# Optimization experiments

Hardware: AMD Instinct MI355X
Metric: run time of the kernel (lower is better)

## Reference

```python
import jax, jax.numpy as jnp
from jax import lax
import numpy as np

D_MODEL = 2048
BATCH = 4
SEQ = 4096
DEPTH = 1

HEAD_DIM = 128
Q_BLOCK = 128
A_Q_HEADS = 8
A_KV_HEADS = 2
A_REP = A_Q_HEADS // A_KV_HEADS
ROPE_THETA = 10000.0
ROPE_AXIS_DIM = HEAD_DIM // 2
GRID_W = 64
B_WINDOWS = (128, 512, 2048)
B_DILATIONS = (1, 4, 16)
B_GROUPS = 3
B_HEADS_PER_GROUP = 4
B_HEADS = B_GROUPS * B_HEADS_PER_GROUP
B_SIDE = B_WINDOWS[0] // (2 * B_DILATIONS[0])
A_Q_W = A_Q_HEADS * HEAD_DIM
A_KV_W = A_KV_HEADS * HEAD_DIM
B_W = B_HEADS * HEAD_DIM
IN_WIDTHS = (A_Q_W, A_KV_W, A_KV_W, B_W, B_W, B_W, D_MODEL, D_MODEL)
IN_TOTAL = A_Q_W + 2 * A_KV_W + 3 * B_W + 2 * D_MODEL
A_OUT_W = A_Q_W
B_OUT_W = B_HEADS_PER_GROUP * HEAD_DIM
FFN_HIDDEN = -(-8 * D_MODEL // (3 * 256)) * 256
ALPHA = (2.0 * DEPTH) ** 0.25
BETA = (8.0 * DEPTH) ** -0.25
RMS_EPS = 1e-6
LN_EPS = 1e-5


def _layer_norm(x, g, b):
    x32 = x.astype(jnp.float32)
    mu = jnp.mean(x32, axis=-1, keepdims=True)
    var = jnp.mean(jnp.square(x32 - mu), axis=-1, keepdims=True)
    y = (x32 - mu) * lax.rsqrt(var + LN_EPS) * g.astype(jnp.float32) + b.astype(jnp.float32)
    return y.astype(x.dtype)


def _rms_norm(x, g):
    x32 = x.astype(jnp.float32)
    y = x32 * lax.rsqrt(jnp.mean(jnp.square(x32), axis=-1, keepdims=True) + RMS_EPS)
    return (y * g.astype(jnp.float32)).astype(x.dtype)


def _axial_rope_tables(seq_len):
    rows = seq_len // GRID_W
    row_id = jnp.broadcast_to(jnp.arange(rows)[:, None], (rows, GRID_W)).reshape(-1)
    col_id = jnp.broadcast_to(jnp.arange(GRID_W)[None, :], (rows, GRID_W)).reshape(-1)
    n_freq = ROPE_AXIS_DIM // 2
    freqs = ROPE_THETA ** (-jnp.arange(n_freq, dtype=jnp.float32) / n_freq)
    ang_r = row_id.astype(jnp.float32)[:, None] * freqs[None, :]
    ang_c = col_id.astype(jnp.float32)[:, None] * freqs[None, :]
    return (jnp.cos(ang_r), jnp.sin(ang_r), jnp.cos(ang_c), jnp.sin(ang_c))


def _rotate_half(xh, cos, sin):
    x1, x2 = jnp.split(xh, 2, axis=-1)
    c = cos[None, :, None, :]
    s = sin[None, :, None, :]
    return jnp.concatenate([x1 * c - x2 * s, x2 * c + x1 * s], axis=-1)


def _apply_axial_rope(x, tabs):
    cos_r, sin_r, cos_c, sin_c = tabs
    xr = _rotate_half(x[..., :ROPE_AXIS_DIM], cos_r, sin_r)
    xc = _rotate_half(x[..., ROPE_AXIS_DIM:], cos_c, sin_c)
    return jnp.concatenate([xr, xc], axis=-1).astype(x.dtype)


def _gqa_blocks(q, k, v):
    bsz, seq_len = q.shape[0], q.shape[1]
    nb = seq_len // Q_BLOCK
    qb = q.reshape(bsz, nb, Q_BLOCK, A_KV_HEADS, A_REP, HEAD_DIM).swapaxes(0, 1)

    def one_block(qblk):
        s = jnp.einsum('bqgrd,bkgd->bgrqk', qblk, k, preferred_element_type=jnp.float32)
        p = jax.nn.softmax(s, axis=-1)
        return jnp.einsum('bgrqk,bkgd->bqgrd', p.astype(v.dtype), v)

    o = lax.map(one_block, qb)
    return o.swapaxes(0, 1).reshape(bsz, seq_len, A_OUT_W)


def _dilated_offsets():
    side = jnp.arange(-B_SIDE, B_SIDE + 1, dtype=jnp.int32)
    return jnp.stack([dil * side for dil in B_DILATIONS], axis=0)


def _alibi_slopes():
    i = jnp.arange(1, B_HEADS + 1, dtype=jnp.float32)
    return (2.0 ** (-8.0 * i / B_HEADS)).reshape(B_GROUPS, B_HEADS_PER_GROUP)


def _dilated_window_attention(q, k, v):
    bsz, seq_len = q.shape[0], q.shape[1]
    nb = seq_len // Q_BLOCK
    offs = _dilated_offsets()
    bias = -_alibi_slopes()[:, :, None] * jnp.abs(offs).astype(jnp.float32)[:, None, :]
    g_idx = jnp.arange(B_GROUPS)[None, :, None]

    def one_block(n):
        t = n * Q_BLOCK + jnp.arange(Q_BLOCK)
        pos = t[:, None, None] + offs[None, :, :]
        valid = (pos >= 0) & (pos < seq_len)
        pos_c = jnp.clip(pos, 0, seq_len - 1)
        qblk = lax.dynamic_slice_in_dim(q, n * Q_BLOCK, Q_BLOCK, axis=1)
        ks = k[:, pos_c, g_idx]
        vs = v[:, pos_c, g_idx]
        s = jnp.einsum('bqghd,bqgjhd->bqghj', qblk, ks, preferred_element_type=jnp.float32) + bias
        s = jnp.where(valid[None, :, :, None, :], s, -jnp.inf)
        lse = jax.nn.logsumexp(s, axis=-1, keepdims=True)
        p = jnp.exp(s - lse)
        o = jnp.einsum('bqghj,bqgjhd->bqghd', p.astype(v.dtype), vs)
        w = jax.nn.softmax(lse[..., 0], axis=2)
        return jnp.einsum('bqgh,bqghd->bqhd', w.astype(o.dtype), o)

    o = lax.map(one_block, jnp.arange(nb))
    return o.swapaxes(0, 1).reshape(bsz, seq_len, B_OUT_W)


def _hybrid_layer(x, w_in, b_gate, q_norm_a, k_norm_a, w_proj_a, w_proj_b, w_out,
                  ln1_g, ln1_b, w_ffn_gate, w_ffn_up, w_ffn_down, ln2_g, ln2_b, rope_tabs):
    bsz, seq_len, _ = x.shape
    scale = HEAD_DIM ** -0.5
    split_pts = [int(p) for p in np.cumsum(IN_WIDTHS)[:-1]]
    qa, ka, va, qb, kb, vb, ga, gb = jnp.split(x @ w_in, split_pts, axis=-1)
    qa = _apply_axial_rope(_rms_norm(qa.reshape(bsz, seq_len, A_Q_HEADS, HEAD_DIM), q_norm_a), rope_tabs)
    ka = _apply_axial_rope(_rms_norm(ka.reshape(bsz, seq_len, A_KV_HEADS, HEAD_DIM), k_norm_a), rope_tabs)
    va = va.reshape(bsz, seq_len, A_KV_HEADS, HEAD_DIM)
    out_a = _gqa_blocks(qa * scale, ka, va)
    shp = (bsz, seq_len, B_GROUPS, B_HEADS_PER_GROUP, HEAD_DIM)
    out_b = _dilated_window_attention(qb.reshape(shp) * scale, kb.reshape(shp), vb.reshape(shp))
    gate_a = jax.nn.sigmoid(ga + b_gate[0])
    gate_b = jax.nn.sigmoid(gb + b_gate[1])
    mixed = (gate_a * (out_a @ w_proj_a) + gate_b * (out_b @ w_proj_b)) @ w_out
    x = _layer_norm(ALPHA * x + mixed, ln1_g, ln1_b)
    h = jax.nn.silu(x @ w_ffn_gate) * (x @ w_ffn_up)
    x = _layer_norm(ALPHA * x + h @ w_ffn_down, ln2_g, ln2_b)
    return x


def setup_inputs(seed: int = 0) -> dict:
    key = jax.random.key(seed)
    ks = jax.random.split(key, 16)
    f32 = jnp.float32

    def nrm(k, shape, fan_in, s=1.0):
        return jax.random.normal(k, shape, f32) * (s * fan_in ** -0.5)

    col_scale = jnp.concatenate([jnp.full((w,), sc, f32) for w, sc in
                                 zip(IN_WIDTHS, (1.0, 1.0, BETA, 1.0, 1.0, BETA, 1.0, 1.0))])
    return {
        'x': jax.random.normal(ks[0], (BATCH, SEQ, D_MODEL), f32),
        'w_in': nrm(ks[1], (DEPTH, D_MODEL, IN_TOTAL), D_MODEL) * col_scale,
        'b_gate': 0.02 * jax.random.normal(ks[2], (DEPTH, 2, D_MODEL), f32),
        'q_norm_a': 1.0 + 0.02 * jax.random.normal(ks[3], (DEPTH, HEAD_DIM), f32),
        'k_norm_a': 1.0 + 0.02 * jax.random.normal(ks[4], (DEPTH, HEAD_DIM), f32),
        'w_proj_a': nrm(ks[5], (DEPTH, A_OUT_W, D_MODEL), A_OUT_W, BETA),
        'w_proj_b': nrm(ks[6], (DEPTH, B_OUT_W, D_MODEL), B_OUT_W, BETA),
        'w_out': nrm(ks[7], (DEPTH, D_MODEL, D_MODEL), D_MODEL, BETA),
        'ln1_g': 1.0 + 0.02 * jax.random.normal(ks[8], (DEPTH, D_MODEL), f32),
        'ln1_b': 0.02 * jax.random.normal(ks[9], (DEPTH, D_MODEL), f32),
        'w_ffn_gate': nrm(ks[10], (DEPTH, D_MODEL, FFN_HIDDEN), D_MODEL),
        'w_ffn_up': nrm(ks[11], (DEPTH, D_MODEL, FFN_HIDDEN), D_MODEL),
        'w_ffn_down': nrm(ks[12], (DEPTH, FFN_HIDDEN, D_MODEL), FFN_HIDDEN, BETA),
        'ln2_g': 1.0 + 0.02 * jax.random.normal(ks[13], (DEPTH, D_MODEL), f32),
        'ln2_b': 0.02 * jax.random.normal(ks[14], (DEPTH, D_MODEL), f32),
    }


def reference(x, w_in, b_gate, q_norm_a, k_norm_a, w_proj_a, w_proj_b, w_out,
              ln1_g, ln1_b, w_ffn_gate, w_ffn_up, w_ffn_down, ln2_g, ln2_b):
    rope_tabs = _axial_rope_tables(x.shape[1])
    for l in range(DEPTH):
        x = _hybrid_layer(x, w_in[l], b_gate[l], q_norm_a[l], k_norm_a[l], w_proj_a[l], w_proj_b[l],
                          w_out[l], ln1_g[l], ln1_b[l], w_ffn_gate[l], w_ffn_up[l], w_ffn_down[l],
                          ln2_g[l], ln2_b[l], rope_tabs)
    return x
```

## Files before the change

kernel.hip:

```cpp
#include <hip/hip_runtime.h>
#include <hip/hip_bf16.h>
#include <hip/hip_cooperative_groups.h>
#include <cstdio>
#include <cstdint>
#include <cmath>
namespace cg = cooperative_groups;
namespace pg8 {
#define PG8_LAS __attribute__((address_space(3)))
typedef unsigned short bf16_t;
typedef short bf16x8 __attribute__((ext_vector_type(8)));
typedef float f32x4 __attribute__((ext_vector_type(4)));
typedef unsigned u32x4 __attribute__((ext_vector_type(4)));
constexpr int BM = 256, BK = 64, HALF = 128, HTB = HALF * BK * 2  , STAGE_BYTES = 8 * HTB, NXCD = 8, WGM = 8;

__host__ __device__ __forceinline__ int lds_byte(int r, int c) { const int st = (r >> 4) * 2 + (c >> 5), rr = r & 15, cc = c & 31, ob = rr * 64 + cc * 2; return st * 1024 + (ob ^ (((ob >> 9) & 1) << 5)); }
__host__ __device__ __forceinline__ void stage_rc(int b, int& R, int& C) { const int st = b / 1024, sb = b % 1024, swz = sb ^ (((sb >> 9) & 1) << 5); R = (st >> 1) * 16 + swz / 64; C = (st & 1) * 32 + (swz % 64) / 2; }
__host__ __device__ __forceinline__ int perm32(int rho) { const int n = rho >> 4, i = rho & 15; return 8 * (i >> 2) + 4 * n + (i & 3); }

struct Unit { int pm, pn; };
struct Gemm { const bf16_t* A; const bf16_t* Bt; int M, N, K; };

struct StaticOrder {
    int nM, nN, nwg, G, c;
    __host__ __device__ void init(int M, int N, int G_, int c_) { nM = M / BM; nN = N / BM; nwg = nM * nN; G = G_; c = c_; }
// ... 259 lines not shown
using bf16 = __hip_bfloat16;
constexpr int D = 128, NW = 8, QBLK = 32, KVBLK = 64;
constexpr float SCALE = 0.088388347648318440f;
constexpr float THR = 8.f;
constexpr float LOG2E = 1.4426950408889634f;
constexpr size_t SHM_V = KVBLK * D * 2, SHM_K = KVBLK * D * 2, SHM_ATTN = 2 * SHM_V + 2 * SHM_K + NW * 64 * 4;
using bf16x8 = __attribute__((ext_vector_type(8))) short;
using s16x4  = __attribute__((ext_vector_type(4))) short;
using f32x16 = __attribute__((ext_vector_type(16))) float;
using u32x4  = __attribute__((ext_vector_type(4))) unsigned;
#define KSWZ(row, colB) ((row) * 256 + ((colB) ^ (((row) & 7) << 4)))
#define SBAR() __builtin_amdgcn_sched_barrier(0)
__device__ __forceinline__ int crow(int r, int hi) { return (r & 3) + 8 * (r >> 2) + 4 * hi; }
__device__ __forceinline__ unsigned cvtpk(float lo, float hi) { return pg8::cvt_pk_bf16(lo, hi); }
__device__ __forceinline__ void partialSM(f32x16& p0, f32x16& p1, float& m_reg, float& mn, float& alpha) {
  constexpr float C = SCALE * LOG2E;
  float pmax = p0[0]; for (int r = 1; r < 16; ++r) pmax = fmaxf(pmax, p0[r]); for (int r = 0; r < 16; ++r) pmax = fmaxf(pmax, p1[r]);
  { auto rr = __builtin_amdgcn_permlane32_swap(__float_as_uint(pmax), __float_as_uint(pmax), false, false);
    pmax = fmaxf(__uint_as_float(rr[0]), __uint_as_float(rr[1])); }
  if (__builtin_expect(__all(pmax - m_reg <= THR / SCALE), 1)) { mn = m_reg; alpha = 1.f; }
  else { mn = fmaxf(m_reg, pmax); alpha = __builtin_amdgcn_exp2f((m_reg - mn) * C); m_reg = mn; }
  float mnC = -mn * C;
  for (int r = 0; r < 16; ++r) p0[r] = fmaf(p0[r], C, mnC); for (int r = 0; r < 16; ++r) p1[r] = fmaf(p1[r], C, mnC);
  for (int r = 0; r < 16; ++r) p0[r] = __builtin_amdgcn_exp2f(p0[r]);
}
__device__ __forceinline__ void partialSM_win(f32x16& p0, f32x16& p1, float& m_reg, float& mn, float& alpha, float ef, float slope2) {
  constexpr float C = SCALE * LOG2E;
#pragma unroll
  for (int r = 0; r < 16; ++r) { const float o0 = (float)((r & 3) + 8 * (r >> 2));
    const float d0 = fabsf(ef + o0), d1 = fabsf(ef + (o0 + 32.f));
    const float t0 = fmaf(p0[r], C, -slope2 * d0), t1 = fmaf(p1[r], C, -slope2 * d1);
    p0[r] = d0 > 64.5f ? -1e30f : t0; p1[r] = d1 > 64.5f ? -1e30f : t1; }
  float pmax = p0[0]; for (int r = 1; r < 16; ++r) pmax = fmaxf(pmax, p0[r]); for (int r = 0; r < 16; ++r) pmax = fmaxf(pmax, p1[r]);
  { auto rr = __builtin_amdgcn_permlane32_swap(__float_as_uint(pmax), __float_as_uint(pmax), false, false);
    pmax = fmaxf(__uint_as_float(rr[0]), __uint_as_float(rr[1])); }
  if (__builtin_expect(__all(pmax - m_reg <= THR * LOG2E), 1)) { mn = m_reg; alpha = 1.f; }
  else { mn = fmaxf(m_reg, pmax); alpha = __builtin_amdgcn_exp2f(m_reg - mn); m_reg = mn; }
  for (int r = 0; r < 16; ++r) p0[r] = p0[r] - mn; for (int r = 0; r < 16; ++r) p1[r] = p1[r] - mn;
  for (int r = 0; r < 16; ++r) p0[r] = __builtin_amdgcn_exp2f(p0[r]);
}
__device__ __forceinline__ void finishSM(f32x16& p0, f32x16& p1, float alpha, float& l_reg, bf16x8& pa0, bf16x8& pa1, bf16x8& pa2, bf16x8& pa3) {
  for (int r = 0; r < 16; ++r) p1[r] = __builtin_amdgcn_exp2f(p1[r]);
  float ps = 0; for (int r = 0; r < 16; ++r) ps += p0[r]; for (int r = 0; r < 16; ++r) ps += p1[r];
  { auto rr = __builtin_amdgcn_permlane32_swap(__float_as_uint(ps), __float_as_uint(ps), false, false);
    ps = __uint_as_float(rr[0]) + __uint_as_float(rr[1]); }
  l_reg = l_reg * alpha + ps;
#define PK4(P, BASE, OUT) do { unsigned a0 = cvtpk(P[BASE + 0], P[BASE + 1]), a1 = cvtpk(P[BASE + 2], P[BASE + 3]);   \
    unsigned b0 = cvtpk(P[BASE + 4], P[BASE + 5]), b1 = cvtpk(P[BASE + 6], P[BASE + 7]);                              \
    auto r0 = __builtin_amdgcn_permlane32_swap(a0, b0, false, false); auto r1 = __builtin_amdgcn_permlane32_swap(a1, b1, false, false); \
    u32x4 w = {r0[0], r1[0], r0[1], r1[1]}; OUT = *reinterpret_cast<bf16x8*>(&w); } while (0)
  PK4(p0, 0, pa0); PK4(p0, 8, pa1); PK4(p1, 0, pa2); PK4(p1, 8, pa3);
#undef PK4
}
__device__ __forceinline__ void qkt(f32x16& p0, f32x16& p1, const bf16* Ks, const bf16x8* qr, int r32, int hi) {
  p0 = f32x16{}; p1 = f32x16{};
  for (int d0 = 0; d0 < 8; ++d0) { int cb = (d0 * 16 + hi * 8) * 2;
    bf16x8 b0 = *reinterpret_cast<const bf16x8*>((const char*)Ks + KSWZ(r32, cb));
    bf16x8 b1 = *reinterpret_cast<const bf16x8*>((const char*)Ks + KSWZ(32 + r32, cb));
    p0 = __builtin_amdgcn_mfma_f32_32x32x16_bf16(b0, qr[d0], p0, 0, 0, 0);
    p1 = __builtin_amdgcn_mfma_f32_32x32x16_bf16(b1, qr[d0], p1, 0, 0, 0); }
}
__device__ __forceinline__ int v_st(int k, int c) { const int kk = (k & ~0xC) | ((k & 4) << 1) | ((k & 8) >> 1); return ((kk >> 3) * 4 + (c >> 5)) * 512 + ((kk & 7) * 32 + (c & 31)) * 2; }
__device__ __forceinline__ int v_rd_base(int lane) { return ((lane & 3) << 3) | (((lane >> 2) & 3) << 6) | (((lane >> 4) & 1) << 5) | (((lane >> 5) & 1) << 8); }
constexpr int v_rd_off(int d0, int ks, int half) { return d0 * 512 + ks * 4096 + half * 2048; }
template <int OFF> __device__ __forceinline__ s16x4 tr_read(int vb) {
  s16x4 r; asm volatile("ds_read_b64_tr_b16 %0, %1 offset:%2" : "=&v"(r) : "v"(vb), "i"(OFF) : "memory"); return r;
}
template <int D0> __device__ __forceinline__ void pv_one(f32x16& od, int vb, bf16x8 pa0, bf16x8 pa1, bf16x8 pa2, bf16x8 pa3) {
  const s16x4 l0 = tr_read<v_rd_off(D0, 0, 0)>(vb), h0 = tr_read<v_rd_off(D0, 0, 1)>(vb), l1 = tr_read<v_rd_off(D0, 1, 0)>(vb), h1 = tr_read<v_rd_off(D0, 1, 1)>(vb);
  const s16x4 l2 = tr_read<v_rd_off(D0, 2, 0)>(vb), h2 = tr_read<v_rd_off(D0, 2, 1)>(vb), l3 = tr_read<v_rd_off(D0, 3, 0)>(vb), h3 = tr_read<v_rd_off(D0, 3, 1)>(vb);
  asm volatile("s_waitcnt lgkmcnt(0)" ::: "memory"); SBAR();
#define PK(L, H) (bf16x8){L[0], L[1], L[2], L[3], H[0], H[1], H[2], H[3]}
  od = __builtin_amdgcn_mfma_f32_32x32x16_bf16(pa0, PK(l0, h0), od, 0, 0, 0);
  od = __builtin_amdgcn_mfma_f32_32x32x16_bf16(pa1, PK(l1, h1), od, 0, 0, 0);
  od = __builtin_amdgcn_mfma_f32_32x32x16_bf16(pa2, PK(l2, h2), od, 0, 0, 0);
  od = __builtin_amdgcn_mfma_f32_32x32x16_bf16(pa3, PK(l3, h3), od, 0, 0, 0);
#undef PK
}
__device__ __forceinline__ void pv_d0(f32x16* o, int vb, bf16x8 pa0, bf16x8 pa1, bf16x8 pa2, bf16x8 pa3) {
  pv_one<0>(o[0], vb, pa0, pa1, pa2, pa3); pv_one<1>(o[1], vb, pa0, pa1, pa2, pa3); pv_one<2>(o[2], vb, pa0, pa1, pa2, pa3); pv_one<3>(o[3], vb, pa0, pa1, pa2, pa3);
}

template <bool WIN>
__device__ __forceinline__ void attn_unit(const bf16* __restrict__ Qb, long ldq, const bf16* __restrict__ Kh, const bf16* __restrict__ Vh, long ldk,
                                          bf16* __restrict__ Ob, long ldo, int NT, char* lds, int e0, float slope2, float* __restrict__ lse_out, long ldl, const int tid) {
  const int wid = tid >> 6, lane = tid & 63, r32 = lane & 31, hi = lane >> 5;
  bf16* V_lds = (bf16*)lds; bf16* K_lds = (bf16*)(lds + 2 * SHM_V);
  float* ws = (float*)(lds + 2 * SHM_V + 2 * SHM_K) + wid * 64; float* li_l = ws; float* al_l = ws + 32;
  float m_reg = WIN ? -1e20f : -1e30f, l_reg = 0; f32x16 o[4] = {}; bf16x8 qr[8];
  const bf16* Qw = Qb + (long)(wid * QBLK + r32) * ldq + hi * 8;
#pragma unroll
  for (int d0 = 0; d0 < 8; ++d0) qr[d0] = *reinterpret_cast<const bf16x8*>(Qw + d0 * 16);
  const int sr = tid >> 4, sc = (tid & 15) * 8, vst0 = v_st(sr, sc), vst1 = v_st(32 + sr, sc);
  const int vb0 = (int)(uintptr_t)V_lds + v_rd_base(lane);
  float ef = (float)(e0 + 4 * hi - (wid * QBLK + r32));
  struct { bf16x8 vs0, vs1, ks0, ks1; } sr_[2];
  const unsigned voff0 = (unsigned)(sr * (int)ldk + sc) * 2u, voff1 = voff0 + (unsigned)(32 * (int)ldk) * 2u;
#define SLOAD(i, k0) do { const char* vt_ = (const char*)Vh + (size_t)(k0) * (size_t)ldk * 2; const char* kt_ = (const char*)Kh + (size_t)(k0) * (size_t)ldk * 2; \
    sr_[i].vs0 = *reinterpret_cast<const bf16x8*>(vt_ + voff0); sr_[i].vs1 = *reinterpret_cast<const bf16x8*>(vt_ + voff1); \
    sr_[i].ks0 = *reinterpret_cast<const bf16x8*>(kt_ + voff0); sr_[i].ks1 = *reinterpret_cast<const bf16x8*>(kt_ + voff1); } while (0)
#define SWRITE(b, i) do { *(bf16x8*)((char*)V_lds + (b) * SHM_V + vst0) = sr_[i].vs0;          \
    *(bf16x8*)((char*)V_lds + (b) * SHM_V + vst1) = sr_[i].vs1; int kc = sc * 2;               \
    *(bf16x8*)((char*)K_lds + (b) * SHM_K + KSWZ(sr, kc)) = sr_[i].ks0;                       \
    *(bf16x8*)((char*)K_lds + (b) * SHM_K + KSWZ(32 + sr, kc)) = sr_[i].ks1; } while (0)
#define SWAIT() do { asm volatile("s_waitcnt vmcnt(4)" ::: "memory"); } while (0)
#define RESC(a) do { if (__any((a) < 1.f)) { if (hi == 0) al_l[r32] = (a); asm volatile("s_waitcnt lgkmcnt(0)" ::: "memory"); \
    for (int d = 0; d < 4; ++d) for (int r = 0; r < 16; ++r) o[d][r] *= al_l[crow(r, hi)]; } } while (0)
#define PSM(P0, P1, MN, AL) do { if constexpr (WIN) { partialSM_win(P0, P1, m_reg, MN, AL, ef, slope2); ef += 64.f; } else partialSM(P0, P1, m_reg, MN, AL); } while (0)
  f32x16 pA0, pA1, pB0, pB1; float mnA, mnB, alA, alB; bf16x8 pa0, pa1, pa2, pa3;
  constexpr int SE = 0, SO = 1;
  SLOAD(SE, 0); asm volatile("s_waitcnt vmcnt(0)" ::: "memory"); SWRITE(0, SE); __syncthreads();
  qkt(pA0, pA1, K_lds, qr, r32, hi); PSM(pA0, pA1, mnA, alA);
  SLOAD(SO, KVBLK); if (2 < NT) SLOAD(SE, 2 * KVBLK);
  SWAIT(); SWRITE(1, SO); __syncthreads();
  for (int j = 1; j + 1 < NT; j += 2) {
    SBAR(); qkt(pB0, pB1, (bf16*)((char*)K_lds + SHM_K), qr, r32, hi);
    finishSM(pA0, pA1, alA, l_reg, pa0, pa1, pa2, pa3); SBAR();
    SLOAD(SO, (j + 2) * KVBLK); SBAR();
    pv_d0(o, vb0, pa0, pa1, pa2, pa3); PSM(pB0, pB1, mnB, alB);
    __syncthreads(); SWAIT(); SWRITE(0, SE);
    RESC(alB); __syncthreads();
    SBAR(); qkt(pA0, pA1, K_lds, qr, r32, hi);
    finishSM(pB0, pB1, alB, l_reg, pa0, pa1, pa2, pa3); SBAR();
    if (j + 3 < NT) SLOAD(SE, (j + 3) * KVBLK); SBAR();
    pv_d0(o, vb0 + (int)SHM_V, pa0, pa1, pa2, pa3); PSM(pA0, pA1, mnA, alA);
    __syncthreads(); SWAIT(); SWRITE(1, SO);
    RESC(alA); __syncthreads();
  }
  SBAR(); qkt(pB0, pB1, (bf16*)((char*)K_lds + SHM_K), qr, r32, hi);
  finishSM(pA0, pA1, alA, l_reg, pa0, pa1, pa2, pa3); SBAR();
  pv_d0(o, vb0, pa0, pa1, pa2, pa3); PSM(pB0, pB1, mnB, alB);
  __syncthreads(); RESC(alB);
  finishSM(pB0, pB1, alB, l_reg, pa0, pa1, pa2, pa3); SBAR();
  pv_d0(o, vb0 + (int)SHM_V, pa0, pa1, pa2, pa3);
  if (hi == 0) li_l[r32] = l_reg; asm volatile("s_waitcnt lgkmcnt(0)" ::: "memory");
  if constexpr (WIN) { if (hi == 0) lse_out[(long)(wid * QBLK + r32) * ldl] = (m_reg + __builtin_amdgcn_logf(l_reg)) * 0.6931471805599453f; }
  float rli[16];
#pragma unroll
  for (int r = 0; r < 16; ++r) rli[r] = __builtin_amdgcn_rcpf(li_l[crow(r, hi)]);
  bf16* Ow = Ob + (long)(wid * QBLK) * ldo;
#pragma unroll
  for (int r = 0; r < 16; ++r) { int orow = crow(r, hi);
    for (int d0 = 0; d0 < 4; ++d0) Ow[(long)orow * ldo + d0 * 32 + r32] = __float2bfloat16(o[d0][r] * rli[r]); }
#undef SLOAD
#undef SWRITE
#undef SWAIT
#undef RESC
#undef PSM
}
#undef KSWZ
#undef SBAR
}
#define LAS __attribute__((address_space(3)))
typedef unsigned short bf16u;
typedef unsigned v4u __attribute__((ext_vector_type(4)));
typedef unsigned v2u __attribute__((ext_vector_type(2)));
typedef float f32x4 __attribute__((ext_vector_type(4)));

constexpr int M = 16384, DM = 2048, SEQ = 4096, NIN = 10240, NQKV = 6144, NGATE = 4096, FF = 5632;
constexpr float ALPHA = 1.189207115002721f;
constexpr float RMS_EPS = 1e-6f, LN_EPS = 1e-5f;
constexpr int NTHR = 512, NWAVES = 8;
constexpr int LDS_BYTES = 131072 + 2048;

constexpr size_t MiB = 1u << 20;
constexpr size_t WS_WGU = 1 * MiB, WS_WDN = 45 * MiB, WS_WOUT = 67 * MiB, WS_WPA = 75 * MiB, WS_WPB = 79 * MiB;
constexpr size_t WS_WIN = 81 * MiB, WS_XB = 121 * MiB, WS_QKV = 185 * MiB, WS_G = 377 * MiB, WS_END = 505 * MiB;
constexpr size_t WS_OA = 81 * MiB, WS_OBP = 113 * MiB, WS_LSE = 161 * MiB, WS_OB = 162 * MiB;
constexpr size_t WS_MP = 185 * MiB, WS_X1B = 249 * MiB, WS_H = 313 * MiB;

struct Params {
    const float *x, *w_in, *b_gate, *qn, *kn, *wpa, *wpb, *wout, *ln1g, *ln1b, *wg, *wu, *wd, *ln2g, *ln2b;
    float* out; unsigned char* ws;
};

__device__ __forceinline__ unsigned f2bf(float f) { unsigned u = __builtin_bit_cast(unsigned, f); return (u + 0x7fffu + ((u >> 16) & 1u)) >> 16; }
__device__ __forceinline__ unsigned pk2(float lo, float hi) { return f2bf(lo) | (f2bf(hi) << 16); }
__device__ __forceinline__ float bf2f(unsigned short h) { return __uint_as_float((unsigned)h << 16); }
__device__ __forceinline__ float wave_sum(float v) {
#pragma unroll
    for (int o = 1; o < 64; o <<= 1) v += __shfl_xor(v, o);
    return v;
}

__device__ __forceinline__ void transpose_item(const float* W, int K, int N, bf16u* WT, int k0, int n0, int drow0, LAS float* scr, int lane) {
#pragma unroll 8
    for (int i = 0; i < 32; ++i) { const int kk = 2 * i + (lane >> 5); scr[kk * 33 + (lane & 31)] = W[(size_t)(k0 + kk) * N + n0 + (lane & 31)]; }
    asm volatile("s_waitcnt lgkmcnt(0)" ::: "memory");
    const int c = lane & 7;
#pragma unroll
    for (int j = 0; j < 4; ++j) { const int n = (lane >> 3) + 8 * j; const LAS float* s = scr + (8 * c) * 33 + n;
        v4u o; o.x = pk2(s[0 * 33], s[1 * 33]); o.y = pk2(s[2 * 33], s[3 * 33]); o.z = pk2(s[4 * 33], s[5 * 33]); o.w = pk2(s[6 * 33], s[7 * 33]);
        *(v4u*)(WT + (size_t)(drow0 + n) * K + k0 + 8 * c) = o; }
    asm volatile("s_waitcnt lgkmcnt(0)" ::: "memory");
}

__device__ __forceinline__ void ln_row(const float* src, const float* g, const float* b, float* dst, bf16u* dstb, int lane) {
    const f32x4* xr = (const f32x4*)src + lane;
    f32x4 v[8]; float s = 0.f;
#pragma unroll
    for (int j = 0; j < 8; ++j) { v[j] = xr[64 * j]; s += (v[j].x + v[j].y) + (v[j].z + v[j].w); }
    const float mean = wave_sum(s) * (1.f / DM); float s2 = 0.f;
#pragma unroll
    for (int j = 0; j < 8; ++j) { v[j] = v[j] - mean; s2 += (v[j].x * v[j].x + v[j].y * v[j].y) + (v[j].z * v[j].z + v[j].w * v[j].w); }
    const float rstd = 1.f / sqrtf(wave_sum(s2) * (1.f / DM) + LN_EPS);
    f32x4* o4 = (f32x4*)dst + lane;
#pragma unroll
    for (int j = 0; j < 8; ++j) { const f32x4 gg = ((const f32x4*)g)[64 * j + lane], bb = ((const f32x4*)b)[64 * j + lane];
        const f32x4 y = v[j] * rstd * gg + bb; o4[64 * j] = y;
        if (dstb) { v2u w; w.x = pk2(y.x, y.y); w.y = pk2(y.z, y.w); ((v2u*)dstb)[64 * j + lane] = w; } }
}

__global__ void __launch_bounds__(NTHR, 2) mega_fwd(Params p) {
    extern __shared__ __attribute__((aligned(16))) unsigned char lds[];
    cg::grid_group grid = cg::this_grid();
    const int wave = __builtin_amdgcn_readfirstlane((int)threadIdx.x >> 6);
#define FRESH_LANE(L) int L; asm volatile("v_mbcnt_lo_u32_b32 %0, -1, 0\n\tv_mbcnt_hi_u32_b32 %0, -1, %0" : "=v"(L))
    const int G = gridDim.x, bx = blockIdx.x;
    const int vcu = (G % 8 == 0) ? (bx % 8) * (G / 8) + bx / 8 : bx;
    const int gw = vcu * NWAVES + wave, NGW = G * NWAVES;
    unsigned char* ws = p.ws;
    bf16u* WGU = (bf16u*)(ws + WS_WGU); bf16u* WDN = (bf16u*)(ws + WS_WDN); bf16u* WOUT = (bf16u*)(ws + WS_WOUT);
    bf16u* WPA = (bf16u*)(ws + WS_WPA); bf16u* WPB = (bf16u*)(ws + WS_WPB); bf16u* WINT = (bf16u*)(ws + WS_WIN);
    bf16u* XB = (bf16u*)(ws + WS_XB); bf16u* QKV = (bf16u*)(ws + WS_QKV); bf16u* GB = (bf16u*)(ws + WS_G);
    bf16u* OA = (bf16u*)(ws + WS_OA); bf16u* OBP = (bf16u*)(ws + WS_OBP); float* LSE = (float*)(ws + WS_LSE); bf16u* OB = (bf16u*)(ws + WS_OB);
    bf16u* MP = (bf16u*)(ws + WS_MP); bf16u* X1B = (bf16u*)(ws + WS_X1B); bf16u* HB = (bf16u*)(ws + WS_H);
    LAS unsigned char* ldsl = (LAS unsigned char*)lds;

    {
        FRESH_LANE(lane); const int tid = wave * 64 + lane;
        LAS float* scr = (LAS float*)(ldsl + wave * 8704);
        constexpr int I_IN = 32 * 320, I_G = 32 * 176, I_U = I_G, I_D = 88 * 64, I_O = 32 * 64, I_PA = 16 * 64, I_PB = 8 * 64;
        constexpr int NITEMS = I_IN + I_G + I_U + I_D + I_O + I_PA + I_PB;
        for (int it = gw; it < NITEMS; it += NGW) {
            int r = it;
            if (r < I_IN) { const int kb = r / 320, nb = r % 320; transpose_item(p.w_in, 2048, NIN, WINT, 64 * kb, 32 * nb, 32 * nb, scr, lane); continue; } r -= I_IN;
            if (r < I_G) { const int kb = r / 176, nb = r % 176, n0 = 32 * nb; transpose_item(p.wg, 2048, FF, WGU, 64 * kb, n0, 256 * (n0 >> 7) + (n0 & 127), scr, lane); continue; } r -= I_G;
            if (r < I_U) { const int kb = r / 176, nb = r % 176, n0 = 32 * nb; transpose_item(p.wu, 2048, FF, WGU, 64 * kb, n0, 256 * (n0 >> 7) + 128 + (n0 & 127), scr, lane); continue; } r -= I_U;
            if (r < I_D) { const int kb = r / 64, nb = r % 64; transpose_item(p.wd, FF, 2048, WDN, 64 * kb, 32 * nb, 32 * nb, scr, lane); continue; } r -= I_D;
            if (r < I_O) { const int kb = r / 64, nb = r % 64; transpose_item(p.wout, 2048, 2048, WOUT, 64 * kb, 32 * nb, 32 * nb, scr, lane); continue; } r -= I_O;
            if (r < I_PA) { const int kb = r / 64, nb = r % 64; transpose_item(p.wpa, 1024, 2048, WPA, 64 * kb, 32 * nb, 32 * nb, scr, lane); continue; } r -= I_PA;
            { const int kb = r / 64, nb = r % 64; transpose_item(p.wpb, 512, 2048, WPB, 64 * kb, 32 * nb, 32 * nb, scr, lane); }
        }
        const size_t n8 = (size_t)M * DM / 8;
        for (size_t i = (size_t)bx * NTHR + tid; i < n8; i += (size_t)G * NTHR) {
            const f32x4 a = ((const f32x4*)p.x)[2 * i], b = ((const f32x4*)p.x)[2 * i + 1];
            v4u o; o.x = pk2(a.x, a.y); o.y = pk2(a.z, a.w); o.z = pk2(b.x, b.y); o.w = pk2(b.z, b.w);
            ((v4u*)XB)[i] = o;
        }
    }
    grid.sync();

    {
        pg8::Gemm g{XB, WINT, M, NIN, DM}; pg8::StaticOrder S; S.init(M, NIN, G, bx);
        pg8::EpiQKVG E{QKV, GB, p.b_gate};
        FRESH_LANE(lane); pg8::gemm_phase<pg8::EpiQKVG, pg8::StaticOrder, true, PG8_SP2>(ldsl, g, S, E, wave * 64 + lane);
    }
    grid.sync();

    {
        FRESH_LANE(lane);
        const int i = lane & 31, h2 = lane >> 5;
        const float freq = __builtin_amdgcn_exp2f(-(float)i * (13.287712379549449f / 32.f));
        const float gq0 = p.qn[i], gq1 = p.qn[i + 32], gq2 = p.qn[i + 64], gq3 = p.qn[i + 96];
        const float gk0 = p.kn[i], gk1 = p.kn[i + 32], gk2 = p.kn[i + 64], gk3 = p.kn[i + 96];
        for (int t = gw; t < M; t += NGW) {
            const int pos = t & (SEQ - 1), rid = pos >> 6, cid = pos & 63;
            float ar = (float)rid * freq * 0.15915494309189535f, ac = (float)cid * freq * 0.15915494309189535f;
            ar -= floorf(ar); ac -= floorf(ac);
            const float sr = __builtin_amdgcn_sinf(ar), cr = __builtin_amdgcn_cosf(ar), sc = __builtin_amdgcn_sinf(ac), cc = __builtin_amdgcn_cosf(ac);
#pragma unroll
            for (int it = 0; it < 5; ++it) {
                const int head = 2 * it + h2; bf16u* hp = QKV + (size_t)t * NQKV + head * 128;
                float a = bf2f(hp[i]), b = bf2f(hp[i + 32]), c = bf2f(hp[i + 64]), d = bf2f(hp[i + 96]);
                float ss = (a * a + b * b) + (c * c + d * d);
#pragma unroll
                for (int o = 1; o < 32; o <<= 1) ss += __shfl_xor(ss, o);
                const float rs = 1.f / sqrtf(ss * (1.f / 128.f) + RMS_EPS);
                const bool isq = head < 8;
                a *= rs * (isq ? gq0 : gk0); b *= rs * (isq ? gq1 : gk1); c *= rs * (isq ? gq2 : gk2); d *= rs * (isq ? gq3 : gk3);
                hp[i] = (bf16u)f2bf(a * cr - b * sr); hp[i + 32] = (bf16u)f2bf(b * cr + a * sr);
                hp[i + 64] = (bf16u)f2bf(c * cc - d * sc); hp[i + 96] = (bf16u)f2bf(d * cc + c * sc);
            }
        }
    }
    grid.sync();

    {
        FRESH_LANE(lane); const int tid = wave * 64 + lane;
        const att::bf16* Q = (const att::bf16*)QKV;
        for (int u = vcu; u < 512; u += G) {
            const int bk = u >> 6, b = bk >> 1, kvh = bk & 1, rem = u & 63, hq = kvh * 4 + (rem >> 4), qblk = rem & 15;
            const size_t row0 = (size_t)b * SEQ;
            att::attn_unit<false>(Q + (row0 + qblk * 256) * NQKV + hq * 128, NQKV, Q + row0 * NQKV + 1024 + kvh * 128, Q + row0 * NQKV + 1280 + kvh * 128, NQKV,
                                  (att::bf16*)OA + (row0 + qblk * 256) * 1024 + hq * 128, 1024, SEQ / 64, (char*)lds, 0, 0.f, nullptr, 0, tid);
        }
        FRESH_LANE(laneb); const int tidb = wave * 64 + laneb;
        for (int u = vcu; u < 768; u += G) {
            const int g = u >> 8, idx = u & 255, b = idx >> 6, h = (idx >> 4) & 3, sub = idx & 15;
            const int dil = g == 0 ? 1 : (g == 1 ? 4 : 16), lsub = SEQ / dil;
            const int c = g == 0 ? 0 : (g == 1 ? (sub >> 2) : sub), qblk = g == 0 ? sub : (g == 1 ? (sub & 3) : 0);
            const int q0 = qblk * 256, NT = g == 2 ? 4 : 6;
            int kv0 = q0 - 64; if (kv0 > lsub - 64 * NT) kv0 = lsub - 64 * NT; if (kv0 < 0) kv0 = 0;
            const int gh = g * 4 + h;
            const float slope2 = __builtin_amdgcn_exp2f(-8.f * (float)(gh + 1) / 12.f) * (float)dil * 1.4426950408889634f;
            const size_t row0 = (size_t)b * SEQ + c;
            att::attn_unit<true>(Q + (row0 + (size_t)dil * q0) * NQKV + 1536 + gh * 128, (long)dil * NQKV,
                                 Q + (row0 + (size_t)dil * kv0) * NQKV + 3072 + gh * 128, Q + (row0 + (size_t)dil * kv0) * NQKV + 4608 + gh * 128, (long)dil * NQKV,
                                 (att::bf16*)OBP + (size_t)g * M * 512 + (row0 + (size_t)dil * q0) * 512 + h * 128, (long)dil * 512, NT, (char*)lds, kv0 - q0, slope2,
                                 LSE + (size_t)g * M * 4 + (row0 + (size_t)dil * q0) * 4 + h, (long)dil * 4, tidb);
        }
    }
    grid.sync();

    {
        FRESH_LANE(lane);
        for (int t = gw; t < M; t += NGW) {
            const int h = lane >> 4;
            const float l0 = LSE[(size_t)t * 4 + h], l1 = LSE[(size_t)M * 4 + (size_t)t * 4 + h], l2 = LSE[(size_t)2 * M * 4 + (size_t)t * 4 + h];
            const float mx = fmaxf(l0, fmaxf(l1, l2));
            float w0 = __expf(l0 - mx), w1 = __expf(l1 - mx), w2 = __expf(l2 - mx); const float inv = 1.f / (w0 + w1 + w2); w0 *= inv; w1 *= inv; w2 *= inv;
            const v4u a = ((const v4u*)(OBP + (size_t)t * 512))[lane], b = ((const v4u*)(OBP + (size_t)M * 512 + (size_t)t * 512))[lane], c = ((const v4u*)(OBP + (size_t)2 * M * 512 + (size_t)t * 512))[lane];
            v4u o;
#pragma unroll
            for (int e = 0; e < 4; ++e) {
                const float lo = w0 * __uint_as_float(a[e] << 16) + w1 * __uint_as_float(b[e] << 16) + w2 * __uint_as_float(c[e] << 16);
                const float hi = w0 * __uint_as_float(a[e] & 0xffff0000u) + w1 * __uint_as_float(b[e] & 0xffff0000u) + w2 * __uint_as_float(c[e] & 0xffff0000u);
                o[e] = pk2(lo, hi); }
            ((v4u*)(OB + (size_t)t * 512))[lane] = o;
        }
        pg8::Gemm g{OA, WPA, M, DM, 1024}; pg8::StaticOrder S; S.init(M, DM, G, bx);
        pg8::EpiGateA E{p.out, GB};
        FRESH_LANE(lane2); pg8::gemm_phase<pg8::EpiGateA, pg8::StaticOrder, true, PG8_SP2>(ldsl, g, S, E, wave * 64 + lane2);
    }
    grid.sync();

    {
        pg8::Gemm g{OB, WPB, M, DM, 512}; pg8::StaticOrder S; S.init(M, DM, G, bx);
        pg8::EpiGateB E{p.out, GB, MP};
        FRESH_LANE(lane2); pg8::gemm_phase<pg8::EpiGateB, pg8::StaticOrder, true, PG8_SP2>(ldsl, g, S, E, wave * 64 + lane2);
    }
    grid.sync();

    {
        pg8::Gemm g{MP, WOUT, M, DM, DM}; pg8::StaticOrder S; S.init(M, DM, G, bx);
        pg8::EpiResid E{p.x, p.out, ALPHA};
        FRESH_LANE(lane2); pg8::gemm_phase<pg8::EpiResid, pg8::StaticOrder, true, PG8_SP2>(ldsl, g, S, E, wave * 64 + lane2);
    }
    grid.sync();

    { FRESH_LANE(lane); for (int t = gw; t < M; t += NGW) ln_row(p.out + (size_t)t * DM, p.ln1g, p.ln1b, p.out + (size_t)t * DM, X1B + (size_t)t * DM, lane); }
    grid.sync();

    {
        pg8::Gemm g{X1B, WGU, M, 2 * FF, DM}; pg8::StaticOrder S; S.init(M, 2 * FF, G, bx);
        pg8::EpiSwiGLU E{HB};
        FRESH_LANE(lane2); pg8::gemm_phase<pg8::EpiSwiGLU, pg8::StaticOrder, true, PG8_SP2>(ldsl, g, S, E, wave * 64 + lane2);
    }
    grid.sync();

    {
        pg8::Gemm g{HB, WDN, M, DM, FF}; pg8::StaticOrder S; S.init(M, DM, G, bx);
        pg8::EpiResid E{p.out, p.out, ALPHA};
        FRESH_LANE(lane2); pg8::gemm_phase<pg8::EpiResid, pg8::StaticOrder, true, PG8_SP2>(ldsl, g, S, E, wave * 64 + lane2);
    }
    grid.sync();

    { FRESH_LANE(lane); for (int t = gw; t < M; t += NGW) ln_row(p.out + (size_t)t * DM, p.ln2g, p.ln2b, p.out + (size_t)t * DM, nullptr, lane); }
}

extern "C" void kernel_launch(void* const* d_in, const int* in_sizes, int n_in, void* d_out, int out_size, void* d_ws, size_t ws_size, hipStream_t stream) {
    static int grid = 0;
    if (grid == 0) {
        if (n_in != 15 || in_sizes[0] != M * DM || out_size != M * DM || ws_size < WS_END) {
            fprintf(stderr, "kernel_launch: shape mismatch n_in %d in0 %d out %d ws %zu (need %zu)\n", n_in, n_in > 0 ? in_sizes[0] : -1, out_size, ws_size, (size_t)WS_END); grid = -1; return; }
        int dev = 0, cus = 0, per_cu = 0;
        hipGetDevice(&dev); hipDeviceGetAttribute(&cus, hipDeviceAttributeMultiprocessorCount, dev);
        if (hipFuncSetAttribute((const void*)mega_fwd, hipFuncAttributeMaxDynamicSharedMemorySize, LDS_BYTES) != hipSuccess) { fprintf(stderr, "kernel_launch: hipFuncSetAttribute failed\n"); grid = -1; return; }
        if (hipOccupancyMaxActiveBlocksPerMultiprocessor(&per_cu, (const void*)mega_fwd, NTHR, LDS_BYTES) != hipSuccess || per_cu < 1) { fprintf(stderr, "kernel_launch: occupancy query gave %d\n", per_cu); per_cu = 1; }
        (void)hipGetLastError();
        grid = cus * per_cu;
    }
    if (grid < 0) return;
    Params p{};
    p.x = (const float*)d_in[0]; p.w_in = (const float*)d_in[1]; p.b_gate = (const float*)d_in[2]; p.qn = (const float*)d_in[3]; p.kn = (const float*)d_in[4];
    p.wpa = (const float*)d_in[5]; p.wpb = (const float*)d_in[6]; p.wout = (const float*)d_in[7]; p.ln1g = (const float*)d_in[8]; p.ln1b = (const float*)d_in[9];
    p.wg = (const float*)d_in[10]; p.wu = (const float*)d_in[11]; p.wd = (const float*)d_in[12]; p.ln2g = (const float*)d_in[13]; p.ln2b = (const float*)d_in[14];
    p.out = (float*)d_out; p.ws = (unsigned char*)d_ws;
    void* args[] = {&p};
    hipError_t e = hipLaunchCooperativeKernel((const void*)mega_fwd, dim3(grid), dim3(NTHR), args, LDS_BYTES, stream);
    if (e != hipSuccess) fprintf(stderr, "kernel_launch: cooperative launch failed: %s (grid %d)\n", hipGetErrorString(e), grid);
}
```

Measured before the change: 2.600 ms.

## Replace grid.sync with hierarchical per-XCD atomic barrier

Swaps the cooperative-groups grid.sync between phases for a custom two-level barrier. Blocks first arrive on a per-XCD counter, then one leader per XCD arrives on a top-level counter, with spin-waits, timeouts and generation counters. The goal is to cut the cost of device-wide synchronisation across the many phase seams. It also adds REP_* macros for repeating phases, which default to off or to a single pass, so they look like profiling scaffolding. The barrier words sit at the start of the workspace, which risks overlapping other data, and the spin timeout could mask a deadlock.

```diff
diff --git a/kernel.hip b/kernel.hip
--- a/kernel.hip
+++ b/kernel.hip
@@ -435,6 +435,74 @@
 #undef SBAR
 }
 #define LAS __attribute__((address_space(3)))
+#define XB_TMO      128
+#define XB_XCNT(j)  (256  + 64 * (j))
+#define XB_XSUB(j)  (1280 + 64 * (j))
+#define XB_XGEN(j)  (2304 + 64 * (j))
+#define XB_TOP      3328
+#define XB_TOPGEN   3392
+#define XCD_BAR_WORDS 3456
+#define XB_SPIN_CAP (1u << 18)
+
+__device__ __forceinline__ unsigned xb_ld(unsigned* p)              { return __hip_atomic_load(p, __ATOMIC_RELAXED, __HIP_MEMORY_SCOPE_AGENT); }
+__device__ __forceinline__ unsigned xb_add(unsigned* p, unsigned v) { return __hip_atomic_fetch_add(p, v, __ATOMIC_RELAXED, __HIP_MEMORY_SCOPE_AGENT); }
+__device__ __forceinline__ unsigned xb_xcc_id() { return (unsigned)__builtin_amdgcn_s_getreg((3 << 11) | 20) & 0xFu; }
+#define XB_SPIN(cond, bar) do { unsigned _sp = 0; while (cond) { __builtin_amdgcn_s_sleep(1); \
+    if ((++_sp & 255u) == 0u) { if (xb_ld(&(bar)[XB_TMO])) break; if (_sp > XB_SPIN_CAP) { atomicAdd(&(bar)[XB_TMO], 1u); break; } } } } while (0)
+
+struct XcdBarrier {
+    unsigned* bar; unsigned x;
+    volatile LAS unsigned* st;
+};
+
+__device__ __forceinline__ XcdBarrier xcd_barrier_post(unsigned* bar, volatile LAS unsigned* st, bool leader) {
+    XcdBarrier b; b.bar = bar; b.x = xb_xcc_id(); b.st = st;
+    if (leader) (void)xb_add(&bar[XB_XCNT(b.x)], 1u);
+    return b;
+}
+__device__ __forceinline__ void xcd_barrier_complete(unsigned* bar, unsigned x, unsigned& nloc, unsigned& nx) {
+    const unsigned G = gridDim.x * gridDim.y * gridDim.z;
+    unsigned sum, cnt, mine, sp = 0u;
+    for (;;) {
+        sum = 0u; cnt = 0u; mine = 0u;
+#pragma unroll
+        for (unsigned j = 0; j < 16; ++j) { const unsigned c = xb_ld(&bar[XB_XCNT(j)]); sum += c; cnt += (c > 0u) ? 1u : 0u; mine = (j == x) ? c : mine; }
+        if (sum == G) break;
+        __builtin_amdgcn_s_sleep(1);
+        if ((++sp & 255u) == 0u) { if (xb_ld(&bar[XB_TMO])) break; if (sp > XB_SPIN_CAP) { atomicAdd(&bar[XB_TMO], 1u); break; } }
+    }
+    nloc = mine > 0u ? mine : 1u; nx = cnt > 0u ? cnt : 1u;
+}
+
+__device__ __forceinline__ void xcd_barrier(const XcdBarrier& b, bool leader) {
+    asm volatile("s_waitcnt vmcnt(0)" ::: "memory");
+    __syncthreads();
+    if (leader) {
+        unsigned* bar = b.bar;
+        __builtin_amdgcn_s_waitcnt(0);
+        unsigned nloc = b.st[0], nx = b.st[1];
+        if (nloc == 0u) { xcd_barrier_complete(bar, b.x, nloc, nx); b.st[0] = nloc; b.st[1] = nx; }
+        const unsigned old = xb_add(&bar[XB_XSUB(b.x)], 1u);
+        const unsigned gen = old / nloc;
+        if (old + 1u == (gen + 1u) * nloc) {
+            __builtin_amdgcn_fence(__ATOMIC_RELEASE, "agent");
+            asm volatile("s_waitcnt vmcnt(0)" ::: "memory");
+            const unsigned og = xb_add(&bar[XB_TOP], 1u);
+            const unsigned tg = og / nx;
+            if (og + 1u == (tg + 1u) * nx) xb_add(&bar[XB_TOPGEN], 1u);
+            else XB_SPIN(xb_ld(&bar[XB_TOPGEN]) == tg, bar);
+            __builtin_amdgcn_fence(__ATOMIC_ACQUIRE, "agent");
+            xb_add(&bar[XB_XGEN(b.x)], 1u);
+            asm volatile("s_waitcnt vmcnt(0)" ::: "memory");
+        } else {
+            XB_SPIN(xb_ld(&bar[XB_XGEN(b.x)]) == gen, bar);
+            __builtin_amdgcn_fence(__ATOMIC_ACQUIRE, "agent");
+            asm volatile("s_waitcnt vmcnt(0)" ::: "memory");
+        }
+    }
+    __syncthreads();
+}
+
 typedef unsigned short bf16u;
 typedef unsigned v4u __attribute__((ext_vector_type(4)));
 typedef unsigned v2u __attribute__((ext_vector_type(2)));
@@ -494,6 +562,21 @@
         if (dstb) { v2u w; w.x = pk2(y.x, y.y); w.y = pk2(y.z, y.w); ((v2u*)dstb)[64 * j + lane] = w; } }
 }
 
+#ifndef REP_P0
+#define REP_P0 1
+#endif
+#ifndef REP_A
+#define REP_A 1
+#endif
+#ifndef REP_B
+#define REP_B 1
+#endif
+#ifndef REP_SYNC
+#define REP_SYNC 0
+#endif
+#ifndef REP_LN
+#define REP_LN 1
+#endif
 __global__ void __launch_bounds__(NTHR, 2) mega_fwd(Params p) {
     extern __shared__ __attribute__((aligned(16))) unsigned char lds[];
     cg::grid_group grid = cg::this_grid();
@@ -509,8 +592,12 @@
     bf16u* OA = (bf16u*)(ws + WS_OA); bf16u* OBP = (bf16u*)(ws + WS_OBP); float* LSE = (float*)(ws + WS_LSE); bf16u* OB = (bf16u*)(ws + WS_OB);
     bf16u* MP = (bf16u*)(ws + WS_MP); bf16u* X1B = (bf16u*)(ws + WS_X1B); bf16u* HB = (bf16u*)(ws + WS_H);
     LAS unsigned char* ldsl = (LAS unsigned char*)lds;
-
-    {
+    unsigned* barw = (unsigned*)ws;
+    volatile LAS unsigned* MISC = (volatile LAS unsigned*)(ldsl + 131072 + 1024);
+    { FRESH_LANE(l0); if (wave == 0 && l0 < 2) MISC[l0] = 0u; if (bx == 0) for (int i = wave * 64 + l0; i < XCD_BAR_WORDS; i += NTHR) __hip_atomic_store(barw + i, 0u, __ATOMIC_RELAXED, __HIP_MEMORY_SCOPE_AGENT); }
+#define SEAM() do { FRESH_LANE(ls_); xcd_barrier(xbar, wave == 0 && ls_ == 0); } while (0)
+
+    for (int rep_ = 0; rep_ < REP_P0; ++rep_) {
         FRESH_LANE(lane); const int tid = wave * 64 + lane;
         LAS float* scr = (LAS float*)(ldsl + wave * 8704);
         constexpr int I_IN = 32 * 320, I_G = 32 * 176, I_U = I_G, I_D = 88 * 64, I_O = 32 * 64, I_PA = 16 * 64, I_PB = 8 * 64;
@@ -533,13 +620,14 @@
         }
     }
     grid.sync();
+    XcdBarrier xbar; { FRESH_LANE(l1); xbar = xcd_barrier_post(barw, MISC, wave == 0 && l1 == 0); }
 
     {
         pg8::Gemm g{XB, WINT, M, NIN, DM}; pg8::StaticOrder S; S.init(M, NIN, G, bx);
         pg8::EpiQKVG E{QKV, GB, p.b_gate};
         FRESH_LANE(lane); pg8::gemm_phase<pg8::EpiQKVG, pg8::StaticOrder, true, PG8_SP2>(ldsl, g, S, E, wave * 64 + lane);
     }
-    grid.sync();
+    SEAM();
 
     {
         FRESH_LANE(lane);
@@ -567,11 +655,12 @@
             }
         }
     }
-    grid.sync();
+    SEAM();
 
     {
         FRESH_LANE(lane); const int tid = wave * 64 + lane;
         const att::bf16* Q = (const att::bf16*)QKV;
+        for (int rep_ = 0; rep_ < REP_A; ++rep_)
         for (int u = vcu; u < 512; u += G) {
             const int bk = u >> 6, b = bk >> 1, kvh = bk & 1, rem = u & 63, hq = kvh * 4 + (rem >> 4), qblk = rem & 15;
             const size_t row0 = (size_t)b * SEQ;
@@ -579,6 +668,7 @@
                                   (att::bf16*)OA + (row0 + qblk * 256) * 1024 + hq * 128, 1024, SEQ / 64, (char*)lds, 0, 0.f, nullptr, 0, tid);
         }
         FRESH_LANE(laneb); const int tidb = wave * 64 + laneb;
+        for (int rep_ = 0; rep_ < REP_B; ++rep_)
         for (int u = vcu; u < 768; u += G) {
             const int g = u >> 8, idx = u & 255, b = idx >> 6, h = (idx >> 4) & 3, sub = idx & 15;
             const int dil = g == 0 ? 1 : (g == 1 ? 4 : 16), lsub = SEQ / dil;
@@ -594,7 +684,7 @@
                                  LSE + (size_t)g * M * 4 + (row0 + (size_t)dil * q0) * 4 + h, (long)dil * 4, tidb);
         }
     }
-    grid.sync();
+    SEAM();
 
     {
         FRESH_LANE(lane);
@@ -616,38 +706,40 @@
         pg8::EpiGateA E{p.out, GB};
         FRESH_LANE(lane2); pg8::gemm_phase<pg8::EpiGateA, pg8::StaticOrder, true, PG8_SP2>(ldsl, g, S, E, wave * 64 + lane2);
     }
-    grid.sync();
+    SEAM();
 
     {
         pg8::Gemm g{OB, WPB, M, DM, 512}; pg8::StaticOrder S; S.init(M, DM, G, bx);
         pg8::EpiGateB E{p.out, GB, MP};
         FRESH_LANE(lane2); pg8::gemm_phase<pg8::EpiGateB, pg8::StaticOrder, true, PG8_SP2>(ldsl, g, S, E, wave * 64 + lane2);
     }
-    grid.sync();
+    SEAM();
 
     {
         pg8::Gemm g{MP, WOUT, M, DM, DM}; pg8::StaticOrder S; S.init(M, DM, G, bx);
         pg8::EpiResid E{p.x, p.out, ALPHA};
         FRESH_LANE(lane2); pg8::gemm_phase<pg8::EpiResid, pg8::StaticOrder, true, PG8_SP2>(ldsl, g, S, E, wave * 64 + lane2);
     }
-    grid.sync();
-
+    SEAM();
+
+    for (int rep_ = 0; rep_ < REP_SYNC; ++rep_) SEAM();
+    for (int rep_ = 1; rep_ < REP_LN; ++rep_) { FRESH_LANE(lane); for (int t = gw; t < M; t += NGW) ln_row(p.out + (size_t)t * DM, p.ln1g, p.ln1b, (float*)(ws + WS_H) + (size_t)t * DM, X1B + (size_t)t * DM, lane); }
     { FRESH_LANE(lane); for (int t = gw; t < M; t += NGW) ln_row(p.out + (size_t)t * DM, p.ln1g, p.ln1b, p.out + (size_t)t * DM, X1B + (size_t)t * DM, lane); }
-    grid.sync();
+    SEAM();
 
     {
         pg8::Gemm g{X1B, WGU, M, 2 * FF, DM}; pg8::StaticOrder S; S.init(M, 2 * FF, G, bx);
         pg8::EpiSwiGLU E{HB};
         FRESH_LANE(lane2); pg8::gemm_phase<pg8::EpiSwiGLU, pg8::StaticOrder, true, PG8_SP2>(ldsl, g, S, E, wave * 64 + lane2);
     }
-    grid.sync();
+    SEAM();
 
     {
         pg8::Gemm g{HB, WDN, M, DM, FF}; pg8::StaticOrder S; S.init(M, DM, G, bx);
         pg8::EpiResid E{p.out, p.out, ALPHA};
         FRESH_LANE(lane2); pg8::gemm_phase<pg8::EpiResid, pg8::StaticOrder, true, PG8_SP2>(ldsl, g, S, E, wave * 64 + lane2);
     }
-    grid.sync();
+    SEAM();
 
     { FRESH_LANE(lane); for (int t = gw; t < M; t += NGW) ln_row(p.out + (size_t)t * DM, p.ln2g, p.ln2b, p.out + (size_t)t * DM, nullptr, lane); }
 }
```

Result: faster. 2.408 ms (-7.4%).
